# Kernel tuning notes

Measured on AMD Instinct MI355X. Metric: run time of the kernel, lower is better.

Reference implementation:

```python
import math
import jax, jax.numpy as jnp
from jax import lax

D_MODEL = 2048
BATCH = 1
SEQ = 16384
DEPTH = 4

HEAD_DIM = 128
N_HEADS_A = D_MODEL // HEAD_DIM
N_HEADS_B = D_MODEL // HEAD_DIM
N_KV_GROUPS = 4
HEADS_PER_GROUP = N_HEADS_B // N_KV_GROUPS
D_FF = 4 * D_MODEL
N_A_LAYERS = DEPTH // 2
N_B_LAYERS = DEPTH - N_A_LAYERS
Q_BLOCK = 128
CMP_BLOCK = 32
CMP_STRIDE = 16
CMP_HIDDEN = 256
SEL_BLOCK = 64
N_SELECTED = 16
SEL_RATIO = SEL_BLOCK // CMP_STRIDE
WINDOW = 512
N_BUCKETS = 32
REL_MAX_DIST = 2048
ALPHA = (2.0 * DEPTH) ** 0.25
BETA = (8.0 * DEPTH) ** -0.25
LN_EPS = 1e-5
FORCED_SCORE = 1e4
NEG_BIG = -1e30


def layer_norm(x, g, b):
    xf = x.astype(jnp.float32)
    mu = jnp.mean(xf, axis=-1, keepdims=True)
    var = jnp.mean(jnp.square(xf - mu), axis=-1, keepdims=True)
    y = (xf - mu) * lax.rsqrt(var + LN_EPS)
    return (y * g + b).astype(x.dtype)


def masked_softmax(logits, mask):
    logits = jnp.where(mask, logits, NEG_BIG)
    m = jnp.max(logits, axis=-1, keepdims=True)
    e = jnp.where(mask, jnp.exp(logits - m), 0.0)
    return e / jnp.maximum(jnp.sum(e, axis=-1, keepdims=True), 1e-30)


def rel_bucket(dist):
    n = jnp.maximum(dist, 0)
    exact = N_BUCKETS // 2
    nf = jnp.maximum(n, 1).astype(jnp.float32)
    large = exact + (jnp.log(nf / exact) / math.log(REL_MAX_DIST / exact) * (N_BUCKETS - exact)).astype(jnp.int32)
    large = jnp.minimum(large, N_BUCKETS - 1)
    return jnp.where(n < exact, n, large)


def sq_relu_mlp(x, w1, w2):
    return jnp.square(jax.nn.relu(x @ w1)) @ w2


def fox_attention(x, w_in, b_f, w_o):
    B, S, _ = x.shape
    H, dh = N_HEADS_A, HEAD_DIM
    proj = x @ w_in
    q = proj[..., :H * dh].reshape(B, S, H, dh).transpose(0, 2, 1, 3) * (dh ** -0.5)
    k = proj[..., H * dh:2 * H * dh].reshape(B, S, H, dh).transpose(0, 2, 1, 3)
    v = proj[..., 2 * H * dh:3 * H * dh].reshape(B, S, H, dh).transpose(0, 2, 1, 3)
    log_f = jax.nn.log_sigmoid((proj[..., 3 * H * dh:] + b_f).astype(jnp.float32))
    cum = jnp.cumsum(log_f, axis=1).transpose(0, 2, 1)
    key_pos = jnp.arange(S)

    def block(i):
        t0 = i * Q_BLOCK
        t = t0 + jnp.arange(Q_BLOCK)
        qb = lax.dynamic_slice_in_dim(q, t0, Q_BLOCK, axis=2)
        cb = lax.dynamic_slice_in_dim(cum, t0, Q_BLOCK, axis=2)
        logits = jnp.einsum('bhqd,bhkd->bhqk', qb, k).astype(jnp.float32) + (cb[..., :, None] - cum[..., None, :])
        p = masked_softmax(logits, key_pos[None, :] <= t[:, None])
        o = jnp.einsum('bhqk,bhkd->bqhd', p.astype(v.dtype), v)
        return o.reshape(B, Q_BLOCK, H * dh)

    out = lax.map(block, jnp.arange(S // Q_BLOCK))
    out = out.transpose(1, 0, 2, 3).reshape(B, S, H * dh)
    return out @ w_o


def compress_blocks(kv_raw, pos, w1, w2):
    B, G, S, dh = kv_raw.shape
    chunks = kv_raw.reshape(B, G, S // CMP_STRIDE, CMP_STRIDE, dh)
    blocks = jnp.concatenate([chunks[:, :, :-1], chunks[:, :, 1:]], axis=3) + pos
    flat = blocks.reshape(B, G, blocks.shape[2], CMP_BLOCK * dh)
    return jax.nn.gelu(flat @ w1) @ w2


def shared_kv(h, kv_w, cmp_pos_k, cmp_pos_v, cmp_k_w1, cmp_k_w2, cmp_v_w1, cmp_v_w2):
    B, S, _ = h.shape
    kv = (h @ kv_w).reshape(B, S, 6, N_KV_GROUPS, HEAD_DIM).transpose(2, 0, 3, 1, 4)
    k_cmp = compress_blocks(kv[0], cmp_pos_k, cmp_k_w1, cmp_k_w2)
    v_cmp = compress_blocks(kv[1], cmp_pos_v, cmp_v_w1, cmp_v_w2)
    return k_cmp, v_cmp, kv[2], kv[3], kv[4], kv[5]


def nsa_attention(x, w_in, w_o, rel_bias, k_cmp, v_cmp, k_sel, v_sel, k_win, v_win):
    B, S, _ = x.shape
    H, G, R, dh = N_HEADS_B, N_KV_GROUPS, HEADS_PER_GROUP, HEAD_DIM
    proj = x @ w_in
    q = proj[..., :H * dh].reshape(B, S, G, R, dh).transpose(0, 2, 3, 1, 4) * (dh ** -0.5)
    gates = jax.nn.sigmoid(proj[..., H * dh:].astype(jnp.float32)).reshape(B, S, H, 3).astype(x.dtype)
    n_cmp = k_cmp.shape[2]
    n_sel_blocks = S // SEL_BLOCK
    n_top = min(N_SELECTED, n_sel_blocks)
    table = rel_bias.T.reshape(G, R, N_BUCKETS)
    cmp_end = jnp.arange(n_cmp) * CMP_STRIDE + CMP_BLOCK - 1
    k_win_p = jnp.pad(k_win, ((0, 0), (0, 0), (WINDOW, 0), (0, 0)))
    v_win_p = jnp.pad(v_win, ((0, 0), (0, 0), (WINDOW, 0), (0, 0)))
    b_idx = jnp.arange(B)[:, None, None, None]
    g_idx = jnp.arange(G)[:, None, None, None][None]
    g_idx = g_idx.reshape(1, G, 1, 1)
    gi = jnp.arange(G).reshape(1, G, 1, 1, 1)
    ri = jnp.arange(R).reshape(1, 1, R, 1, 1)
    j_blk = jnp.arange(n_sel_blocks)

    def block(i):
        t0 = i * Q_BLOCK
        t = t0 + jnp.arange(Q_BLOCK)
        qb = lax.dynamic_slice_in_dim(q, t0, Q_BLOCK, axis=3)
        d_c = t[:, None] - cmp_end[None, :]
        lg = jnp.einsum('bgrqd,bgnd->bgrqn', qb, k_cmp).astype(jnp.float32) + table[:, :, rel_bucket(d_c)]
        p_cmp = masked_softmax(lg, d_c >= 0)
        o_cmp = jnp.einsum('bgrqn,bgnd->bgrqd', p_cmp.astype(v_cmp.dtype), v_cmp)
        imp = jnp.pad(jnp.sum(p_cmp, axis=2), ((0, 0), (0, 0), (0, 0), (1, 1)))
        imp_sel = imp[..., :-1].reshape(B, G, Q_BLOCK, n_sel_blocks, SEL_RATIO).sum(-1) + imp[..., SEL_RATIO::SEL_RATIO]
        blk_t = t // SEL_BLOCK
        forced = (j_blk[None, :] == 0) | (j_blk[None, :] == blk_t[:, None]) | (j_blk[None, :] == blk_t[:, None] - 1)
        valid = j_blk[None, :] <= blk_t[:, None]
        score = jnp.where(forced, FORCED_SCORE, jnp.where(valid, imp_sel, -1.0))
        _, top = lax.top_k(score, n_top)
        tok = (top[..., None] * SEL_BLOCK + jnp.arange(SEL_BLOCK)).reshape(B, G, Q_BLOCK, n_top * SEL_BLOCK)
        ks = k_sel[b_idx, g_idx, tok]
        vs = v_sel[b_idx, g_idx, tok]
        d_s = t[:, None] - tok
        lg = jnp.einsum('bgrqd,bgqld->bgrql', qb, ks).astype(jnp.float32) + table[gi, ri, rel_bucket(d_s)[:, :, None]]
        p = masked_softmax(lg, (d_s >= 0)[:, :, None])
        o_sel = jnp.einsum('bgrql,bgqld->bgrqd', p.astype(vs.dtype), vs)
        kw = lax.dynamic_slice_in_dim(k_win_p, t0, WINDOW + Q_BLOCK, axis=2)
        vw = lax.dynamic_slice_in_dim(v_win_p, t0, WINDOW + Q_BLOCK, axis=2)
        s = t0 - WINDOW + jnp.arange(WINDOW + Q_BLOCK)
        d_w = t[:, None] - s[None, :]
        mask_w = (s[None, :] >= 0) & (d_w >= 0) & (d_w < WINDOW)
        lg = jnp.einsum('bgrqd,bgkd->bgrqk', qb, kw).astype(jnp.float32) + table[:, :, rel_bucket(d_w)]
        p = masked_softmax(lg, mask_w)
        o_win = jnp.einsum('bgrqk,bgkd->bgrqd', p.astype(vw.dtype), vw)
        to_bqhd = lambda o: o.transpose(0, 3, 1, 2, 4).reshape(B, Q_BLOCK, H, dh)
        g = lax.dynamic_slice_in_dim(gates, t0, Q_BLOCK, axis=1)
        out = g[..., 0:1] * to_bqhd(o_cmp) + g[..., 1:2] * to_bqhd(o_sel) + g[..., 2:3] * to_bqhd(o_win)
        return out.reshape(B, Q_BLOCK, H * dh)

    out = lax.map(block, jnp.arange(S // Q_BLOCK))
    out = out.transpose(1, 0, 2, 3).reshape(B, S, H * dh)
    return out @ w_o


def setup_inputs(seed: int = 0) -> dict:
    key = jax.random.key(seed)
    ks = jax.random.split(key, 24)
    D, dh, G = D_MODEL, HEAD_DIM, N_KV_GROUPS
    nrm = lambda k, shape, scale: jax.random.normal(k, shape, jnp.float32) * scale
    x = nrm(ks[0], (BATCH, SEQ, D), 1.0)
    fox_w_in = jnp.concatenate([
        nrm(ks[1], (N_A_LAYERS, D, 2 * N_HEADS_A * dh), D ** -0.5),
        nrm(ks[2], (N_A_LAYERS, D, N_HEADS_A * dh), BETA * D ** -0.5),
        nrm(ks[3], (N_A_LAYERS, D, N_HEADS_A), D ** -0.5),
    ], axis=-1)
    fox_b_f = 2.0 + nrm(ks[4], (N_A_LAYERS, N_HEADS_A), 1.0)
    fox_w_o = nrm(ks[5], (N_A_LAYERS, D, D), BETA * D ** -0.5)
    nsa_w_in = nrm(ks[6], (N_B_LAYERS, D, N_HEADS_B * dh + 3 * N_HEADS_B), D ** -0.5)
    nsa_w_o = nrm(ks[7], (N_B_LAYERS, D, D), BETA * D ** -0.5)
    slot_scale = jnp.array([1.0, BETA, 1.0, BETA, 1.0, BETA], jnp.float32)[None, :, None]
    kv_w = (nrm(ks[8], (D, 6, G * dh), D ** -0.5) * slot_scale).reshape(D, 6 * G * dh)
    cmp_pos_k = nrm(ks[9], (CMP_BLOCK, dh), 0.1)
    cmp_pos_v = nrm(ks[10], (CMP_BLOCK, dh), 0.1)
    cmp_k_w1 = nrm(ks[11], (CMP_BLOCK * dh, CMP_HIDDEN), (CMP_BLOCK * dh) ** -0.5)
    cmp_k_w2 = nrm(ks[12], (CMP_HIDDEN, dh), CMP_HIDDEN ** -0.5)
    cmp_v_w1 = nrm(ks[13], (CMP_BLOCK * dh, CMP_HIDDEN), (CMP_BLOCK * dh) ** -0.5)
    cmp_v_w2 = nrm(ks[14], (CMP_HIDDEN, dh), CMP_HIDDEN ** -0.5)
    rel_bias = nrm(ks[15], (N_BUCKETS, N_HEADS_B), 0.5)
    mlp_w1 = nrm(ks[16], (DEPTH, D, D_FF), D ** -0.5)
    mlp_w2 = nrm(ks[17], (DEPTH, D_FF, D), BETA * D_FF ** -0.5)
    ln1_g = 1.0 + nrm(ks[18], (DEPTH, D), 0.02)
    ln1_b = nrm(ks[19], (DEPTH, D), 0.02)
    ln2_g = 1.0 + nrm(ks[20], (DEPTH, D), 0.02)
    ln2_b = nrm(ks[21], (DEPTH, D), 0.02)
    return {"x": x, "fox_w_in": fox_w_in, "fox_b_f": fox_b_f, "fox_w_o": fox_w_o,
            "nsa_w_in": nsa_w_in, "nsa_w_o": nsa_w_o, "kv_w": kv_w,
            "cmp_pos_k": cmp_pos_k, "cmp_pos_v": cmp_pos_v,
            "cmp_k_w1": cmp_k_w1, "cmp_k_w2": cmp_k_w2, "cmp_v_w1": cmp_v_w1, "cmp_v_w2": cmp_v_w2,
            "rel_bias": rel_bias, "mlp_w1": mlp_w1, "mlp_w2": mlp_w2,
            "ln1_g": ln1_g, "ln1_b": ln1_b, "ln2_g": ln2_g, "ln2_b": ln2_b}


def reference(x, fox_w_in, fox_b_f, fox_w_o, nsa_w_in, nsa_w_o, kv_w,
              cmp_pos_k, cmp_pos_v, cmp_k_w1, cmp_k_w2, cmp_v_w1, cmp_v_w2,
              rel_bias, mlp_w1, mlp_w2, ln1_g, ln1_b, ln2_g, ln2_b):
    h = x
    kv = None
    for layer in range(DEPTH):
        if layer < N_A_LAYERS:
            mix = fox_attention(h, fox_w_in[layer], fox_b_f[layer], fox_w_o[layer])
        else:
            b = layer - N_A_LAYERS
            mix = nsa_attention(h, nsa_w_in[b], nsa_w_o[b], rel_bias, *kv)
        h = layer_norm(ALPHA * h + mix, ln1_g[layer], ln1_b[layer])
        h = layer_norm(ALPHA * h + sq_relu_mlp(h, mlp_w1[layer], mlp_w2[layer]), ln2_g[layer], ln2_b[layer])
        if layer == N_A_LAYERS - 1:
            kv = shared_kv(h, kv_w, cmp_pos_k, cmp_pos_v, cmp_k_w1, cmp_k_w2, cmp_v_w1, cmp_v_w2)
    return h
```

## Files before the change

### kernel.hip

```cpp
#include <hip/hip_runtime.h>
#include <hip/hip_cooperative_groups.h>
#include <hip/hip_fp16.h>
#include <cstdio>
#include <cstdint>
namespace cg = cooperative_groups;
namespace pg8 {
#define PG8_LAS __attribute__((address_space(3)))
typedef unsigned short bf16_t;
typedef short bf16x8 __attribute__((ext_vector_type(8)));
typedef float f32x4 __attribute__((ext_vector_type(4)));
typedef unsigned u32x4 __attribute__((ext_vector_type(4)));
constexpr int BM = 256, BK = 64, HALF = 128, HTB = HALF * BK * 2  , STAGE_BYTES = 8 * HTB, NXCD = 8, WGM = 8;

__host__ __device__ __forceinline__ int lds_byte(int r, int c) { const int st = (r >> 4) * 2 + (c >> 5), rr = r & 15, cc = c & 31, ob = rr * 64 + cc * 2; return st * 1024 + (ob ^ (((ob >> 9) & 1) << 5)); }
__host__ __device__ __forceinline__ void stage_rc(int b, int& R, int& C) { const int st = b / 1024, sb = b % 1024, swz = sb ^ (((sb >> 9) & 1) << 5); R = (st >> 1) * 16 + swz / 64; C = (st & 1) * 32 + (swz % 64) / 2; }
__host__ __device__ __forceinline__ int perm32(int rho) { const int n = rho >> 4, i = rho & 15; return 8 * (i >> 2) + 4 * n + (i & 3); }

struct Unit { int pm, pn; };
struct Gemm { const bf16_t* A; const bf16_t* Bt; int M, N, K, lda; };

struct StaticOrder {
    int nM, nN, nwg, G, c;
    __host__ __device__ void init(int M, int N, int G_, int c_) { nM = M / BM; nN = N / BM; nwg = nM * nN; G = G_; c = c_; }
    __host__ __device__ bool next(int i, Unit& u) const {
        const long L = (long)i * G + c; if (L >= nwg) return false;
        int wgid = (int)L; { const int q = nwg / NXCD, r = nwg % NXCD, xcd = wgid % NXCD, off = wgid / NXCD; wgid = (xcd < r ? xcd * (q + 1) : r * (q + 1) + (xcd - r) * q) + off; }
        const int nig = WGM * nN, gid = wgid / nig, fm = gid * WGM, gsz = (nM - fm) < WGM ? (nM - fm) : WGM;
        u.pm = fm + ((wgid % nig) % gsz); u.pn = (wgid % nig) / gsz; return true;
    }
    __device__ __forceinline__ void a_ready(const Unit&) const {}
    __device__ __forceinline__ void done(const Unit&) const {}
};


__device__ __forceinline__ unsigned cvt_pk_bf16(float lo, float hi) { unsigned r; asm volatile("v_cvt_pk_bf16_f32 %0, %1, %2" : "=v"(r) : "v"(lo), "v"(hi)); return r; }
typedef float f32x2 __attribute__((ext_vector_type(2)));
template <class Epi, class Sched, bool ALIGN_EPI = false, bool SP2 = false>
__device__ __forceinline__ void gemm_phase(PG8_LAS unsigned char* lds, const Gemm g, const Sched& S, const Epi& E) {
    int tid_ = threadIdx.x; asm volatile("" : "+v"(tid_));
    const int tid = tid_, wid = __builtin_amdgcn_readfirstlane(tid >> 6), lane = tid & 63, wr = wid >> 2, wc = wid & 3, fr = lane & 15, fq = lane >> 4;
    const int K = g.K, nt = K / BK;
    unsigned voffA[2], voffB[2];
#pragma unroll
    for (int i = 0; i < 2; ++i) { int R, C; stage_rc(tid * 16 + i * 8192, R, C); const int Rb = Epi::PERM ? ((R & ~31) + perm32(R & 31)) : R;
        voffA[i] = (unsigned)(R * g.lda + C) * 2u; voffB[i] = (unsigned)(Rb * K + C) * 2u; }
    const size_t kstep = (size_t)(BK * 2);
    const size_t hstepB = (size_t)HALF * K * 2, hstepA = (size_t)HALF * g.lda * 2;
    const size_t tstepB = 2 * hstepB, tstepA = 2 * hstepA;
    const unsigned ldsw = (unsigned)wid * 1024u;
    const int aoff = lds_byte(wr * 64 + fr, fq * 8), boff = lds_byte(wc * 32 + fr, fq * 8);
#define PG8_SA(b, h) (((b) * 2 + (h)) * HTB)
#define PG8_SB(b, h) ((4 + (b) * 2 + (h)) * HTB)
#define PG8_STAGE(bufoff, gbase, voff) do { _Pragma("unroll") for (int _i = 0; _i < 2; ++_i) \
        __builtin_amdgcn_global_load_lds((const unsigned*)((const char*)(gbase) + (voff)[_i]), (PG8_LAS unsigned*)(lds + (bufoff) + ldsw + _i * 8192), 16, 0, 0); } while (0)
#define PG8_LDA(dst, b, h) do { _Pragma("unroll") for (int m = 0; m < 4; ++m) _Pragma("unroll") for (int k = 0; k < 2; ++k) dst[m][k] = *(const PG8_LAS bf16x8*)(lds + PG8_SA(b, h) + aoff + m * 2048 + k * 1024); } while (0)
#define PG8_LDB(dst, b, h) do { _Pragma("unroll") for (int n = 0; n < 2; ++n) _Pragma("unroll") for (int k = 0; k < 2; ++k) dst[n][k] = *(const PG8_LAS bf16x8*)(lds + PG8_SB(b, h) + boff + n * 2048 + k * 1024); } while (0)
#define PG8_MMA(ai, bj, At, Bt) do { __builtin_amdgcn_s_setprio(1); _Pragma("unroll") for (int m = 0; m < 4; ++m) _Pragma("unroll") for (int n = 0; n < 2; ++n) _Pragma("unroll") for (int k = 0; k < 2; ++k) \
        acc[ai][bj][m][n] = __builtin_amdgcn_mfma_f32_16x16x32_bf16(Bt[n][k], At[m][k], acc[ai][bj][m][n], 0, 0, 0); __builtin_amdgcn_s_setprio(0); } while (0)
#define PG8_WAIT_V(n) asm volatile("s_waitcnt vmcnt(" #n ")" ::: "memory")
#define PG8_WAIT_L(n) asm volatile("s_waitcnt lgkmcnt(" #n ")" ::: "memory")
#define PG8_BAR __builtin_amdgcn_s_barrier()
#define PG8_SCHED __builtin_amdgcn_sched_barrier(0)
    Unit cur, nxt; int ui = 0;
    if (!S.next(0, cur)) return;
    f32x4 acc[2][2][4][2];
#pragma unroll
    for (int a = 0; a < 2; ++a)
#pragma unroll
        for (int b = 0; b < 2; ++b)
#pragma unroll
// ... 88 lines not shown
constexpr size_t WS_WKV    = 100 * MiB;
constexpr size_t WS_W1     = 112 * MiB;
constexpr size_t WS_W2     = 240 * MiB;
constexpr size_t WS_WC1    = 368 * MiB;
constexpr size_t WS_HBF    = 372 * MiB;
constexpr size_t WS_PRE    = 436 * MiB;
constexpr size_t WS_A      = 564 * MiB;
constexpr size_t WS_KV     = 820 * MiB;
constexpr size_t WS_RAWK   = 916 * MiB;
constexpr size_t WS_RAWV   = 933 * MiB;
constexpr size_t WS_VT     = 950 * MiB;
constexpr size_t WS_CH     = 966 * MiB;
constexpr size_t WS_KC     = 970 * MiB;
constexpr size_t WS_VC     = 971 * MiB;
constexpr size_t WS_CUM    = 972 * MiB;
constexpr size_t WS_FLOG   = 973 * MiB;
constexpr size_t WS_GATE   = 974 * MiB;
constexpr size_t WS_LUT    = 977 * MiB;
constexpr size_t WS_CBP    = 977 * MiB + 256 * 1024;
constexpr size_t WS_CB     = 977 * MiB + 512 * 1024;
constexpr size_t WS_NRM    = 977 * MiB + 768 * 1024;
constexpr size_t WS_KF     = 978 * MiB;
constexpr size_t WS_BAR    = 994 * MiB;
constexpr size_t WS_END    = 995 * MiB;

constexpr int SHM_K = 16384, SHM_V = 16384;
constexpr int L_V = 0, L_K = 32768, L_WS = 65536, L_CK = 65536 + 2048, L_LUT = 69632, L_END = 69632 + 32768;
constexpr int LDS_BYTES = 147456;

__device__ __forceinline__ u32x4 pack8bf(f32x4 a, f32x4 b) { u32x4 w; w.x = cvt_pk_bf16(a[0], a[1]); w.y = cvt_pk_bf16(a[2], a[3]); w.z = cvt_pk_bf16(b[0], b[1]); w.w = cvt_pk_bf16(b[2], b[3]); return w; }
__device__ __forceinline__ float log_sigmoid_f(float x) { return fminf(x, 0.f) - log1pf(__expf(-fabsf(x))); }
__device__ __forceinline__ float sigmoid_f(float x) { return 1.f / (1.f + __expf(-x)); }
__device__ __forceinline__ float gelu_tanh_f(float x) { const float u = 0.7978845608028654f * (x + 0.044715f * x * x * x); const float t = 1.f - 2.f / (__expf(2.f * u) + 1.f); return 0.5f * x * (1.f + t); }

struct EpiFoxQKV {
    static constexpr bool PERM = true, AFTER_DRAIN = false;
    bf16_t* q; float* flog; const float* bfg;
    __device__ __forceinline__ void operator()(const f32x4 (&acc)[2][2][4][2], const Unit& u, int wr, int wc, int fr, int fq) const {
        const int row0 = u.pm * 256 + wr * 64 + fr; const int colt = u.pn * 256;
        if (colt < 6144) {
            const int t = colt >> 11; bf16_t* base = q + (size_t)t * ((size_t)S_ * DM); const float sc = t == 0 ? QSCALE : 1.f;
            const int c0 = colt - t * 2048 + wc * 32 + 8 * fq;
#pragma unroll
            for (int ai = 0; ai < 2; ++ai)
#pragma unroll
                for (int m = 0; m < 4; ++m) { bf16_t* rowp = base + (size_t)(row0 + ai * 128 + m * 16) * DM + c0;
// ... 74 lines not shown
struct EpiKV {
    static constexpr bool PERM = true, AFTER_DRAIN = false;
    bf16_t* kv; bf16_t* rawk; bf16_t* rawv; bf16_t* vt; bf16_t* kf;
    __device__ __forceinline__ void operator()(const f32x4 (&acc)[2][2][4][2], const Unit& u, int wr, int wc, int fr, int fq) const {
        const int row0 = u.pm * 256 + wr * 64 + fr;
#pragma unroll
        for (int bj = 0; bj < 2; ++bj) {
            const int cg_ = u.pn * 256 + bj * 128; const int slot = cg_ >> 9, g = (cg_ & 511) >> 7; const int d0 = wc * 32 + 8 * fq;
#pragma unroll
            for (int ai = 0; ai < 2; ++ai)
#pragma unroll
                for (int m = 0; m < 4; ++m) { const int row = row0 + ai * 128 + m * 16; const f32x4 a = acc[ai][bj][m][0], b = acc[ai][bj][m][1];
                    if (slot < 2) { bf16_t* dst = (slot == 0 ? rawk : rawv) + ((size_t)g * S_ + row) * 128 + d0; *(u32x4*)dst = pack8bf(a, b); }
                    else if (slot == 2) { const int blk = row >> 6, kin = row & 63;
                        *(u32x4*)(kf + ((size_t)((g * 256 + blk) * 16 + (kin >> 4) * 4 + wc)) * 512 + (fq * 16 + (kin & 15)) * 8) = pack8bf(a, b); }
                    else if (slot == 3) { const u32x4 w = pack8bf(a, b); const int blk = row >> 6, kin = row & 63, pos = vt_pos(kin & 31);
                        bf16_t* dst = vt + ((size_t)((g * 256 + blk) * 16 + (wc * 2 + (fq >> 1)) * 2 + (kin >> 5))) * 512 + ((pos >> 3) * 16 + (fq & 1) * 8) * 8 + (pos & 7);
                        dst[0] = (bf16_t)(w.x & 0xffffu); dst[8] = (bf16_t)(w.x >> 16); dst[16] = (bf16_t)(w.y & 0xffffu); dst[24] = (bf16_t)(w.y >> 16);
                        dst[32] = (bf16_t)(w.z & 0xffffu); dst[40] = (bf16_t)(w.z >> 16); dst[48] = (bf16_t)(w.w & 0xffffu); dst[56] = (bf16_t)(w.w >> 16); }
                    else { *(u32x4*)(kv + (size_t)row * NKV + cg_ + d0) = pack8bf(a, b); } }
        }
    }
};
struct EpiCmp1 {
    static constexpr bool PERM = true, AFTER_DRAIN = false;
    bf16_t* O; const float* bias;
    __device__ __forceinline__ void operator()(const f32x4 (&acc)[2][2][4][2], const Unit& u, int wr, int wc, int fr, int fq) const {
        const int row0 = u.pm * 256 + wr * 64 + fr; const int c0 = wc * 32 + 8 * fq;
#pragma unroll
        for (int bj = 0; bj < 2; ++bj) { const f32x4 b0 = *(const f32x4*)(bias + c0 + bj * 128), b1 = *(const f32x4*)(bias + c0 + bj * 128 + 4);
#pragma unroll
            for (int ai = 0; ai < 2; ++ai)
#pragma unroll
                for (int m = 0; m < 4; ++m) { f32x4 a = acc[ai][bj][m][0] + b0, b = acc[ai][bj][m][1] + b1;
#pragma unroll
                    for (int e = 0; e < 4; ++e) { a[e] = gelu_tanh_f(a[e]); b[e] = gelu_tanh_f(b[e]); }
                    *(u32x4*)(O + (size_t)(row0 + ai * 128 + m * 16) * 256 + c0 + bj * 128) = pack8bf(a, b); } }
    }
};

__device__ __forceinline__ unsigned f2bf(float f) { unsigned u = __builtin_bit_cast(unsigned, f); return (u + 0x7fffu + ((u >> 16) & 1u)) >> 16; }
__device__ __forceinline__ unsigned pk2(float lo, float hi) { return f2bf(lo) | (f2bf(hi) << 16); }
__device__ __forceinline__ float wave_sum(float v) {
#pragma unroll
    for (int o = 1; o < 64; o <<= 1) v += __shfl_xor(v, o);
    return v;
}
template <int CTRL> __device__ __forceinline__ float dppf(float v) { return __uint_as_float((unsigned)__builtin_amdgcn_update_dpp(0, (int)__float_as_uint(v), CTRL, 0xF, 0xF, true)); }
__device__ __forceinline__ float wave_max_fast(float v) {
    v = fmaxf(v, dppf<0xB1>(v)); v = fmaxf(v, dppf<0x4E>(v)); v = fmaxf(v, dppf<0x141>(v)); v = fmaxf(v, dppf<0x140>(v));
    const float a = __uint_as_float((unsigned)__builtin_amdgcn_readlane((int)__float_as_uint(v), 0)), b = __uint_as_float((unsigned)__builtin_amdgcn_readlane((int)__float_as_uint(v), 16));
    const float c = __uint_as_float((unsigned)__builtin_amdgcn_readlane((int)__float_as_uint(v), 32)), d = __uint_as_float((unsigned)__builtin_amdgcn_readlane((int)__float_as_uint(v), 48));
    return fmaxf(fmaxf(a, b), fmaxf(c, d));
}
__device__ __forceinline__ float wave_max(float v) {
#pragma unroll
    for (int o = 1; o < 64; o <<= 1) v = fmaxf(v, __shfl_xor(v, o));
    return v;
}
__device__ __forceinline__ void transpose_item(const float* W, int K, int ld, int ncols, bf16_t* WT, LAS float* scr, int item, int lane) {
    const int nblk = ncols / 32, kb = item / nblk, nb = item % nblk, k0 = 64 * kb, n0 = 32 * nb;
#pragma unroll 8
    for (int i = 0; i < 32; ++i) { const int kk = 2 * i + (lane >> 5); scr[kk * 33 + (lane & 31)] = W[(size_t)(k0 + kk) * ld + n0 + (lane & 31)]; }
    asm volatile("s_waitcnt lgkmcnt(0)" ::: "memory");
    const int c = lane & 7;
#pragma unroll
    for (int j = 0; j < 4; ++j) { const int n = (lane >> 3) + 8 * j; const LAS float* s = scr + (8 * c) * 33 + n;
        u32x4 o; o.x = pk2(s[0 * 33], s[1 * 33]); o.y = pk2(s[2 * 33], s[3 * 33]); o.z = pk2(s[4 * 33], s[5 * 33]); o.w = pk2(s[6 * 33], s[7 * 33]);
        *(u32x4*)(WT + (size_t)(n0 + n) * K + k0 + 8 * c) = o; }
    asm volatile("s_waitcnt lgkmcnt(0)" ::: "memory");
}
__device__ __forceinline__ int rel_bucket_dev(int n) {
    if (n < 16) return n;
    int lg = 16 + (int)(__logf((float)n / 16.0f) / 4.852030263919617f * 16.0f);
    return lg > 31 ? 31 : lg;
}
// ... 32 lines not shown
        const float v = r < 16 ? p->in[I_FOXWIN][(size_t)L * DM * 6160 + (size_t)k * 6160 + 6144 + r] : 0.f;
        ((bf16_t*)(ws + WS_WFOXIN))[(size_t)L * NFOX * DM + (size_t)(6144 + r) * DM + k] = (bf16_t)f2bf(v); }
    for (int i = gt; i < 2 * 256 * DM; i += NGT) { const int L = i / (256 * DM), r = (i / DM) % 256, k = i % DM;
        const float v = r < 48 ? p->in[I_NSAWIN][(size_t)L * DM * 2096 + (size_t)k * 2096 + 2048 + r] : 0.f;
        ((bf16_t*)(ws + WS_WNSAIN))[(size_t)L * NNSA * DM + (size_t)(2048 + r) * DM + k] = (bf16_t)f2bf(v); }
    { const f32x4* x4 = (const f32x4*)p->in[I_X]; u32x2* o = (u32x2*)(ws + WS_HBF);
      for (int i = gt; i < S_ * DM / 4; i += NGT) { const f32x4 v = x4[i]; u32x2 w; w.x = pk2(v[0], v[1]); w.y = pk2(v[2], v[3]); o[i] = w; } }
    { float* lut = (float*)(ws + WS_LUT);
      for (int i = gt; i < 16 * 2048; i += NGT) { const int h = i >> 11, d = i & 2047; lut[i] = p->in[I_RELB][rel_bucket_dev(d) * 16 + h]; } }
    { float* part = (float*)(ws + WS_CBP);
      for (int i = gt; i < 2 * 64 * 256; i += NGT) { const int mat = i / (64 * 256), ch = (i / 256) % 64, c = i % 256;
          const float* pos = p->in[mat ? I_POSV : I_POSK]; const float* w1 = p->in[mat ? I_CV1 : I_CK1]; float s = 0.f;
          for (int j = ch * 64; j < ch * 64 + 64; ++j) s += pos[j] * w1[(size_t)j * 256 + c];
          part[i] = s; } }
    if (gt < 64) ((unsigned*)(ws + WS_NRM))[gt] = 0u;
    { bf16_t* rk = (bf16_t*)(ws + WS_RAWK) + (size_t)4 * S_ * 128; bf16_t* rv = (bf16_t*)(ws + WS_RAWV) + (size_t)4 * S_ * 128;
      for (int i = gt; i < 32 * 128; i += NGT) { rk[i] = 0; rv[i] = 0; } }
}

__device__ __forceinline__ void ln_phase(const float* pre, const float* gam, const float* bet, float* h32, bf16_t* hbf) {
    int tid_ = threadIdx.x; asm volatile("" : "+v"(tid_));
    const int tid = tid_, lane = tid & 63, wave = tid >> 6;
    const int gw = blockIdx.x * 8 + wave, NGW = gridDim.x * 8;
    for (int row = gw; row < S_; row += NGW) {
        const f32x4* xr = (const f32x4*)(pre + (size_t)row * DM) + lane;
        f32x4 v[8]; float s = 0.f;
#pragma unroll
        for (int j = 0; j < 8; ++j) { v[j] = xr[64 * j]; s += (v[j][0] + v[j][1]) + (v[j][2] + v[j][3]); }
        const float mean = wave_sum(s) * (1.f / DM); float s2 = 0.f;
#pragma unroll
        for (int j = 0; j < 8; ++j) { v[j] = v[j] - mean; s2 += (v[j][0] * v[j][0] + v[j][1] * v[j][1]) + (v[j][2] * v[j][2] + v[j][3] * v[j][3]); }
        const float rstd = 1.f / sqrtf(wave_sum(s2) * (1.f / DM) + LN_EPS_);
        f32x4* o4 = (f32x4*)(h32 + (size_t)row * DM) + lane; u32x2* o2 = (u32x2*)(hbf + (size_t)row * DM) + lane;
#pragma unroll
        for (int j = 0; j < 8; ++j) { const f32x4 g4 = ((const f32x4*)gam)[lane + 64 * j], b4 = ((const f32x4*)bet)[lane + 64 * j];
            const f32x4 y = v[j] * rstd * g4 + b4; o4[64 * j] = y; u32x2 w; w.x = pk2(y[0], y[1]); w.y = pk2(y[2], y[3]); o2[64 * j] = w; }
    }
}

__device__ __forceinline__ void scan_phase(KP p, LAS unsigned char* lds, bool do_cbias, int layer) {
    int tid_ = threadIdx.x; asm volatile("" : "+v"(tid_));
    const int tid = tid_; unsigned char* ws = p->ws;
    if (blockIdx.x < 16) {
        const int h = blockIdx.x; const float* fl = (const float*)(ws + WS_FLOG); float* cum = (float*)(ws + WS_CUM) + (size_t)h * S_;
        LAS float* sh = (LAS float*)lds;
        float loc[32]; float tot = 0.f;
#pragma unroll
        for (int i = 0; i < 32; ++i) { loc[i] = fl[(size_t)(tid * 32 + i) * 16 + h]; }
#pragma unroll
        for (int i = 0; i < 32; ++i) { tot += loc[i]; loc[i] = tot; }
        sh[tid] = tot; __syncthreads();
        for (int off = 1; off < 512; off <<= 1) { const float v = tid >= off ? sh[tid - off] : 0.f; __syncthreads(); sh[tid] += v; __syncthreads(); }
        const float excl = sh[tid] - tot;
#pragma unroll
        for (int i = 0; i < 32; ++i) cum[tid * 32 + i] = excl + loc[i];
// ... 3 lines not shown
        const float* part = (const float*)(ws + WS_CBP); float* cb = (float*)(ws + WS_CB);
        const int mat = tid >> 8, c = tid & 255; float s = 0.f;
        for (int ch = 0; ch < 64; ++ch) s += part[(mat * 64 + ch) * 256 + c];
        cb[tid] = s; }
    } else {
        const int nb = (int)gridDim.x - 17, b = (int)blockIdx.x - 17;
        const int h = tid & 15; float mq = 0.f, mk = 0.f;
        const bf16_t* Q = (const bf16_t*)(ws + WS_A); const bf16_t* K = Q + (size_t)S_ * DM;
        for (int t = b * 32 + (tid >> 4); t < S_; t += nb * 32) {
            const u32x4* qp = (const u32x4*)(Q + (size_t)t * DM + h * 128); const u32x4* kp = (const u32x4*)(K + (size_t)t * DM + h * 128);
            float sq = 0.f, sk = 0.f;
#pragma unroll 4
            for (int i = 0; i < 16; ++i) { const u32x4 a = qp[i], c = kp[i];
#pragma unroll
                for (int e = 0; e < 4; ++e) { const float q0 = __uint_as_float(a[e] << 16), q1 = __uint_as_float(a[e] & 0xffff0000u), k0 = __uint_as_float(c[e] << 16), k1 = __uint_as_float(c[e] & 0xffff0000u);
                    sq += q0 * q0 + q1 * q1; sk += k0 * k0 + k1 * k1; } }
            mq = fmaxf(mq, sq); mk = fmaxf(mk, sk);
        }
        mq = fmaxf(mq, __shfl_xor(mq, 16)); mq = fmaxf(mq, __shfl_xor(mq, 32)); mk = fmaxf(mk, __shfl_xor(mk, 16)); mk = fmaxf(mk, __shfl_xor(mk, 32));
        if ((tid & 63) < 16) { unsigned* nr = (unsigned*)(ws + WS_NRM) + (layer * 16 + h) * 2; atomicMax(nr, __float_as_uint(mq)); atomicMax(nr + 1, __float_as_uint(mk)); }
    }
}

__device__ __forceinline__ void cmp2_phase(KP p) {
    int tid_ = threadIdx.x; asm volatile("" : "+v"(tid_));
    const int tid = tid_; unsigned char* ws = p->ws;
    const int rr = tid >> 7, d = tid & 127;
    for (int it = blockIdx.x; it < 2 * 1024; it += gridDim.x) {
        const int mat = it >> 10, row = (it & 1023) * 4 + rr;
        const bf16_t* hid = (const bf16_t*)(ws + WS_CH) + (size_t)mat * 4096 * 256 + (size_t)row * 256;
        const float* w2 = p->in[mat ? I_CV2 : I_CK2];
        float s = 0.f;
        for (int k = 0; k < 256; k += 2) { const unsigned hv = *(const unsigned*)(hid + k);
            s += __uint_as_float(hv << 16) * w2[k * 128 + d]; s += __uint_as_float(hv & 0xffff0000u) * w2[(k + 1) * 128 + d]; }
        if ((row & 1023) == 1023) s = 0.f;
        ((bf16_t*)(ws + (mat ? WS_VC : WS_KC)))[(size_t)row * 128 + d] = (bf16_t)f2bf(s);
    }
}

#define KSWZ(row, colB) ((row) * 256 + ((colB) ^ (((row) & 7) << 4)))
#define SBAR() __builtin_amdgcn_sched_barrier(0)
__device__ __forceinline__ int v_st(int k, int c) { const int kk = (k & ~0xC) | ((k & 4) << 1) | ((k & 8) >> 1); return ((kk >> 3) * 4 + (c >> 5)) * 512 + ((kk & 7) * 32 + (c & 31)) * 2; }
__device__ __forceinline__ int v_rd_base(int lane) { return ((lane & 3) << 3) | (((lane >> 2) & 3) << 6) | (((lane >> 4) & 1) << 5) | (((lane >> 5) & 1) << 8); }
constexpr int v_rd_off(int d0, int ks, int half) { return d0 * 512 + ks * 4096 + half * 2048; }
__device__ __forceinline__ int crow(int r, int hi) { return (r & 3) + 8 * (r >> 2) + 4 * hi; }

__device__ __forceinline__ void qkt(f32x16& p0, f32x16& p1, const LAS unsigned char* Kb, int r32, int hi, const bf16x8* qr) {
#pragma unroll
    for (int r = 0; r < 16; ++r) { p0[r] = 0.f; p1[r] = 0.f; }
    const LAS unsigned char* kb[4];
#pragma unroll
    for (int dd = 0; dd < 4; ++dd) kb[dd] = Kb + KSWZ(r32, (dd * 16 + hi * 8) * 2);
#pragma unroll
    for (int d0 = 0; d0 < 8; ++d0) { const LAS unsigned char* a = kb[d0 & 3] + (d0 >> 2) * 128;
        const bf16x8 b0 = *(const LAS bf16x8*)a;
        const bf16x8 b1 = *(const LAS bf16x8*)(a + 32 * 256);
        p0 = __builtin_amdgcn_mfma_f32_32x32x16_bf16(b0, qr[d0], p0, 0, 0, 0);
// ... 9 lines not shown
        o[d0] = __builtin_amdgcn_mfma_f32_32x32x16_bf16(pa2, (bf16x8){l2[0], l2[1], l2[2], l2[3], h2[0], h2[1], h2[2], h2[3]}, o[d0], 0, 0, 0);   \
        o[d0] = __builtin_amdgcn_mfma_f32_32x32x16_bf16(pa3, (bf16x8){l3[0], l3[1], l3[2], l3[3], h3[0], h3[1], h3[2], h3[3]}, o[d0], 0, 0, 0); } while (0)
    PV_D0(0); PV_D0(1); PV_D0(2); PV_D0(3);
#undef PV_D0
#undef TRRD
}
__device__ __forceinline__ void p_to_frags(const f32x16& p0, const f32x16& p1, bf16x8& pa0, bf16x8& pa1, bf16x8& pa2, bf16x8& pa3) {
#define PK4(P, B_, OUT) do { unsigned a0 = cvt_pk_bf16(P[B_+0], P[B_+1]), a1 = cvt_pk_bf16(P[B_+2], P[B_+3]);                          \
        unsigned b0 = cvt_pk_bf16(P[B_+4], P[B_+5]), b1 = cvt_pk_bf16(P[B_+6], P[B_+7]);                                             \
        auto r0 = __builtin_amdgcn_permlane32_swap(a0, b0, false, false); auto r1 = __builtin_amdgcn_permlane32_swap(a1, b1, false, false); \
        u32x4 w = {r0[0], r1[0], r0[1], r1[1]}; OUT = *reinterpret_cast<bf16x8*>(&w); } while (0)
    PK4(p0, 0, pa0); PK4(p0, 8, pa1); PK4(p1, 0, pa2); PK4(p1, 8, pa3);
#undef PK4
}
__device__ __forceinline__ float half_swap_max(float v) { auto rr = __builtin_amdgcn_permlane32_swap(__float_as_uint(v), __float_as_uint(v), false, false); return fmaxf(__uint_as_float(rr[0]), __uint_as_float(rr[1])); }
__device__ __forceinline__ float half_swap_sum(float v) { auto rr = __builtin_amdgcn_permlane32_swap(__float_as_uint(v), __float_as_uint(v), false, false); return __uint_as_float(rr[0]) + __uint_as_float(rr[1]); }
__device__ __forceinline__ float online_sm(f32x16& p0, f32x16& p1, float& m, float& l) {
    float pmax = p0[0];
#pragma unroll
    for (int r = 1; r < 16; ++r) pmax = fmaxf(pmax, p0[r]);
#pragma unroll
    for (int r = 0; r < 16; ++r) pmax = fmaxf(pmax, p1[r]);
    pmax = half_swap_max(pmax);
    const float mn = fmaxf(m, pmax); const float alpha = __builtin_amdgcn_exp2f((m - mn) * L2E); m = mn;
    const float mnL = -mn * L2E; float ps = 0.f;
#pragma unroll
    for (int r = 0; r < 16; ++r) { p0[r] = __builtin_amdgcn_exp2f(fmaf(p0[r], L2E, mnL)); p1[r] = __builtin_amdgcn_exp2f(fmaf(p1[r], L2E, mnL)); ps += p0[r] + p1[r]; }
    ps = half_swap_sum(ps);
    l = l * alpha + ps;
    return alpha;
}

struct FL {
    const bf16_t* K; const bf16_t* V; int kstride, vstride;
    int j_lo, j_hi;
    const float* cum; float cq;
    int t_lane, t_w0;
    const LAS float* lut;
    __half* imp;
};
template <int MODE>
__device__ __forceinline__ void flash_loop(LAS unsigned char* lds, const FL& a, const bf16x8* qr, float& m, float& l, f32x16* o, float inv_l) {
    int tid_ = threadIdx.x; asm volatile("" : "+v"(tid_));
    const int tid = tid_, wid = __builtin_amdgcn_readfirstlane(tid >> 6), lane = tid & 63, r32 = lane & 31, hi = lane >> 5;
    LAS unsigned char* V_lds = lds + L_V; LAS unsigned char* K_lds = lds + L_K;
    LAS float* al_l = (LAS float*)(lds + L_WS) + wid * 64 + 32;
    LAS float* ckb = (LAS float*)(lds + L_CK);
// ... 358 lines not shown
        if (nloc == 0u) { xcd_barrier_complete(bar, b.x, nloc, nx); b.st[0] = nloc; b.st[1] = nx; }
        const unsigned old = xb_add(&bar[XB_XSUB(b.x)], 1u);
        const unsigned gen = old / nloc;
        if (old + 1u == (gen + 1u) * nloc) {
            __builtin_amdgcn_fence(__ATOMIC_RELEASE, "agent");
            asm volatile("s_waitcnt vmcnt(0)" ::: "memory");
            const unsigned og = xb_add(&bar[XB_TOP], 1u);
            const unsigned tg = og / nx;
            if (og + 1u == (tg + 1u) * nx) xb_add(&bar[XB_TOPGEN], 1u);
            else XB_SPIN(xb_ld(&bar[XB_TOPGEN]) == tg, bar);
            __builtin_amdgcn_fence(__ATOMIC_ACQUIRE, "agent");
            xb_add(&bar[XB_XGEN(b.x)], 1u);
            asm volatile("s_waitcnt vmcnt(0)" ::: "memory");
        } else {
            XB_SPIN(xb_ld(&bar[XB_XGEN(b.x)]) == gen, bar);
            __builtin_amdgcn_fence(__ATOMIC_ACQUIRE, "agent");
            asm volatile("s_waitcnt vmcnt(0)" ::: "memory");
        }
    }
    __syncthreads();
}


#define RUN_GEMM(EpiT, epi, Aptr, Btptr, Mv, Nv, Kv, ldav, cidx) do { const pg8::Gemm g_{(Aptr), (Btptr), (Mv), (Nv), (Kv), (ldav)}; pg8::StaticOrder so_; so_.init((Mv), (Nv), (int)gridDim.x, (cidx)); \
        pg8::gemm_phase<EpiT, pg8::StaticOrder, true, true>(lds, g_, so_, (epi)); } while (0)

__global__ void __launch_bounds__(512, 2) mega_fwd(Params p_unused) {
    extern __shared__ __attribute__((aligned(16))) unsigned char lds_raw[];
    LAS unsigned char* lds = (LAS unsigned char*)lds_raw;
    cg::grid_group grid = cg::this_grid();
    const size_t SD = (size_t)S_ * DM;
#define WSP(off) (KARGS()->ws + (off))
    LAS unsigned* bst = (LAS unsigned*)(lds + LDS_BYTES - 16);
    if (threadIdx.x < 4) bst[threadIdx.x] = 0u;
    __syncthreads();
    (void)xcd_barrier_post((unsigned*)(KARGS()->ws + WS_BAR), (volatile LAS unsigned*)bst);
#define GSYNC() do { XcdBarrier b_; b_.bar = (unsigned*)(KARGS()->ws + WS_BAR); b_.x = xb_xcc_id(); b_.st = (volatile LAS unsigned*)bst; xcd_barrier(b_); } while (0)
    prologue(KARGS(), lds);
    grid.sync();
#pragma nounroll
    for (int L = 0; L < 4; ++L) {
        const int bid = (int)blockIdx.x, G = (int)gridDim.x;
        if (L < 2) {
            { KP p = KARGS(); unsigned char* ws = p->ws; bf16_t* A0 = (bf16_t*)(ws + WS_A);
              EpiFoxQKV E{A0, (float*)(ws + WS_FLOG), p->in[I_FOXBF] + L * 16};
              RUN_GEMM(EpiFoxQKV, E, (const bf16_t*)(ws + WS_HBF), (const bf16_t*)(ws + WS_WFOXIN) + (size_t)L * NFOX * DM, S_, NFOX, DM, DM, bid); }
            GSYNC();
            scan_phase(KARGS(), lds, L == 0, L);
            GSYNC();
            fox_attn_phase(KARGS(), lds, L);
            GSYNC();
        } else {
            if (L == 2) {
                { KP p = KARGS(); unsigned char* ws = p->ws;
                  EpiKV E{(bf16_t*)(ws + WS_KV), (bf16_t*)(ws + WS_RAWK), (bf16_t*)(ws + WS_RAWV), (bf16_t*)(ws + WS_VT), (bf16_t*)(ws + WS_KF)};
                  RUN_GEMM(EpiKV, E, (const bf16_t*)(ws + WS_HBF), (const bf16_t*)(ws + WS_WKV), S_, NKV, DM, DM, bid); }
                GSYNC();
#pragma nounroll
                for (int mat = 0; mat < 2; ++mat) { KP p = KARGS(); unsigned char* ws = p->ws;
                    EpiCmp1 E{(bf16_t*)(ws + WS_CH) + (size_t)mat * 4096 * 256, (const float*)(ws + WS_CB) + mat * 256};
                    RUN_GEMM(EpiCmp1, E, (const bf16_t*)(ws + (mat ? WS_RAWV : WS_RAWK)), (const bf16_t*)(ws + WS_WC1) + (size_t)mat * 256 * 4096, 4096, 256, 4096, 2048, (bid + G - 16 * mat) % G);
                }
                GSYNC();
                cmp2_phase(KARGS());
                GSYNC();
            }
            { KP p = KARGS(); unsigned char* ws = p->ws;
              EpiNsaQ E{(bf16_t*)(ws + WS_A), (float*)(ws + WS_GATE)};
              RUN_GEMM(EpiNsaQ, E, (const bf16_t*)(ws + WS_HBF), (const bf16_t*)(ws + WS_WNSAIN) + (size_t)(L - 2) * NNSA * DM, S_, NNSA, DM, DM, bid); }
            GSYNC();
            nsa_attn_phase(KARGS(), lds);
            GSYNC();
        }
        { KP p = KARGS(); unsigned char* ws = p->ws; bf16_t* A0 = (bf16_t*)(ws + WS_A);
          const float* hres = L == 0 ? p->in[I_X] : p->out;
          const bf16_t* attn = L < 2 ? A0 + 3 * SD : A0 + SD;
          const bf16_t* wo = L < 2 ? (const bf16_t*)(ws + WS_WFOXO) + (size_t)L * DM * DM : (const bf16_t*)(ws + WS_WNSAO) + (size_t)(L - 2) * DM * DM;
          EpiRes E{hres, (float*)(ws + WS_PRE)}; RUN_GEMM(EpiRes, E, attn, wo, S_, DM, DM, DM, bid); }
        GSYNC();
        { KP p = KARGS(); ln_phase((const float*)(p->ws + WS_PRE), p->in[I_LN1G] + L * DM, p->in[I_LN1B] + L * DM, p->out, (bf16_t*)(p->ws + WS_HBF)); }
        GSYNC();
        { KP p = KARGS(); unsigned char* ws = p->ws;
          EpiRelu2 E{(bf16_t*)(ws + WS_A)}; RUN_GEMM(EpiRelu2, E, (const bf16_t*)(ws + WS_HBF), (const bf16_t*)(ws + WS_W1) + (size_t)L * FF * DM, S_, FF, DM, DM, bid); }
        GSYNC();
        { KP p = KARGS(); unsigned char* ws = p->ws;
          EpiRes E{p->out, (float*)(ws + WS_PRE)}; RUN_GEMM(EpiRes, E, (const bf16_t*)(ws + WS_A), (const bf16_t*)(ws + WS_W2) + (size_t)L * DM * FF, S_, DM, FF, FF, bid); }
        GSYNC();
// ... 27 lines not shown
```

Measured before the change: 11.45 ms.

## Split-K compression GEMM, prefetch LayerNorm rows, and skip redundant softmax rescale

The K=4096 compression GEMM, which had only 32 output tiles per matrix, is now split into 8 K-chunks per matrix. Each chunk writes fp32 partials, and cmp2_phase sums them, adds the bias and applies GELU in LDS before the second projection. This exposes far more parallel work units in place of a small, K-serial GEMM, at the cost of extra fp32 partial traffic. The LayerNorm phase now prefetches the next row into registers and uses a DPP-based wave sum. Attention skips the running-max rescale when the new block max stays within a threshold of the current max, which lazily updates m.

```diff
diff --git a/kernel.hip b/kernel.hip
--- a/kernel.hip
+++ b/kernel.hip
@@ -17,7 +17,7 @@
 __host__ __device__ __forceinline__ int perm32(int rho) { const int n = rho >> 4, i = rho & 15; return 8 * (i >> 2) + 4 * n + (i & 3); }
 
 struct Unit { int pm, pn; };
-struct Gemm { const bf16_t* A; const bf16_t* Bt; int M, N, K, lda; };
+struct Gemm { const bf16_t* A; const bf16_t* Bt; int M, N, K, lda, ldb; };
 
 struct StaticOrder {
     int nM, nN, nwg, G, c;
@@ -43,9 +43,9 @@
     unsigned voffA[2], voffB[2];
 #pragma unroll
     for (int i = 0; i < 2; ++i) { int R, C; stage_rc(tid * 16 + i * 8192, R, C); const int Rb = Epi::PERM ? ((R & ~31) + perm32(R & 31)) : R;
-        voffA[i] = (unsigned)(R * g.lda + C) * 2u; voffB[i] = (unsigned)(Rb * K + C) * 2u; }
+        voffA[i] = (unsigned)(R * g.lda + C) * 2u; voffB[i] = (unsigned)(Rb * g.ldb + C) * 2u; }
     const size_t kstep = (size_t)(BK * 2);
-    const size_t hstepB = (size_t)HALF * K * 2, hstepA = (size_t)HALF * g.lda * 2;
+    const size_t hstepB = (size_t)HALF * g.ldb * 2, hstepA = (size_t)HALF * g.lda * 2;
     const size_t tstepB = 2 * hstepB, tstepA = 2 * hstepA;
     const unsigned ldsw = (unsigned)wid * 1024u;
     const int aoff = lds_byte(wr * 64 + fr, fq * 8), boff = lds_byte(wc * 32 + fr, fq * 8);
@@ -180,6 +180,7 @@
 constexpr size_t WS_NRM    = 977 * MiB + 768 * 1024;
 constexpr size_t WS_KF     = 978 * MiB;
 constexpr size_t WS_BAR    = 994 * MiB;
+constexpr size_t WS_CPART  = 436 * MiB;
 constexpr size_t WS_END    = 995 * MiB;
 
 constexpr int SHM_K = 16384, SHM_V = 16384;
@@ -300,20 +301,17 @@
         }
     }
 };
-struct EpiCmp1 {
+struct EpiPart {
     static constexpr bool PERM = true, AFTER_DRAIN = false;
-    bf16_t* O; const float* bias;
+    float* P;
     __device__ __forceinline__ void operator()(const f32x4 (&acc)[2][2][4][2], const Unit& u, int wr, int wc, int fr, int fq) const {
         const int row0 = u.pm * 256 + wr * 64 + fr; const int c0 = wc * 32 + 8 * fq;
 #pragma unroll
-        for (int bj = 0; bj < 2; ++bj) { const f32x4 b0 = *(const f32x4*)(bias + c0 + bj * 128), b1 = *(const f32x4*)(bias + c0 + bj * 128 + 4);
-#pragma unroll
-            for (int ai = 0; ai < 2; ++ai)
-#pragma unroll
-                for (int m = 0; m < 4; ++m) { f32x4 a = acc[ai][bj][m][0] + b0, b = acc[ai][bj][m][1] + b1;
-#pragma unroll
-                    for (int e = 0; e < 4; ++e) { a[e] = gelu_tanh_f(a[e]); b[e] = gelu_tanh_f(b[e]); }
-                    *(u32x4*)(O + (size_t)(row0 + ai * 128 + m * 16) * 256 + c0 + bj * 128) = pack8bf(a, b); } }
+        for (int ai = 0; ai < 2; ++ai)
+#pragma unroll
+            for (int m = 0; m < 4; ++m) { float* rowp = P + (size_t)(row0 + ai * 128 + m * 16) * 256 + c0;
+#pragma unroll
+                for (int bj = 0; bj < 2; ++bj) { *(f32x4*)(rowp + bj * 128) = acc[ai][bj][m][0]; *(f32x4*)(rowp + bj * 128 + 4) = acc[ai][bj][m][1]; } }
     }
 };
 
@@ -330,6 +328,12 @@
     const float a = __uint_as_float((unsigned)__builtin_amdgcn_readlane((int)__float_as_uint(v), 0)), b = __uint_as_float((unsigned)__builtin_amdgcn_readlane((int)__float_as_uint(v), 16));
     const float c = __uint_as_float((unsigned)__builtin_amdgcn_readlane((int)__float_as_uint(v), 32)), d = __uint_as_float((unsigned)__builtin_amdgcn_readlane((int)__float_as_uint(v), 48));
     return fmaxf(fmaxf(a, b), fmaxf(c, d));
+}
+__device__ __forceinline__ float wave_sum_fast(float v) {
+    v += dppf<0xB1>(v); v += dppf<0x4E>(v); v += dppf<0x141>(v); v += dppf<0x140>(v);
+    const float a = __uint_as_float((unsigned)__builtin_amdgcn_readlane((int)__float_as_uint(v), 0)), b = __uint_as_float((unsigned)__builtin_amdgcn_readlane((int)__float_as_uint(v), 16));
+    const float c = __uint_as_float((unsigned)__builtin_amdgcn_readlane((int)__float_as_uint(v), 32)), d = __uint_as_float((unsigned)__builtin_amdgcn_readlane((int)__float_as_uint(v), 48));
+    return (a + b) + (c + d);
 }
 __device__ __forceinline__ float wave_max(float v) {
 #pragma unroll
@@ -408,15 +412,22 @@
     int tid_ = threadIdx.x; asm volatile("" : "+v"(tid_));
     const int tid = tid_, lane = tid & 63, wave = tid >> 6;
     const int gw = blockIdx.x * 8 + wave, NGW = gridDim.x * 8;
+    f32x4 nx[8];
+    if (gw < S_) { const f32x4* xr = (const f32x4*)(pre + (size_t)gw * DM) + lane;
+#pragma unroll
+        for (int j = 0; j < 8; ++j) nx[j] = xr[64 * j]; }
+#pragma nounroll
     for (int row = gw; row < S_; row += NGW) {
-        const f32x4* xr = (const f32x4*)(pre + (size_t)row * DM) + lane;
         f32x4 v[8]; float s = 0.f;
 #pragma unroll
-        for (int j = 0; j < 8; ++j) { v[j] = xr[64 * j]; s += (v[j][0] + v[j][1]) + (v[j][2] + v[j][3]); }
-        const float mean = wave_sum(s) * (1.f / DM); float s2 = 0.f;
+        for (int j = 0; j < 8; ++j) { v[j] = nx[j]; s += (v[j][0] + v[j][1]) + (v[j][2] + v[j][3]); }
+        if (row + NGW < S_) { const f32x4* xr = (const f32x4*)(pre + (size_t)(row + NGW) * DM) + lane;
+#pragma unroll
+            for (int j = 0; j < 8; ++j) nx[j] = xr[64 * j]; }
+        const float mean = wave_sum_fast(s) * (1.f / DM); float s2 = 0.f;
 #pragma unroll
         for (int j = 0; j < 8; ++j) { v[j] = v[j] - mean; s2 += (v[j][0] * v[j][0] + v[j][1] * v[j][1]) + (v[j][2] * v[j][2] + v[j][3] * v[j][3]); }
-        const float rstd = 1.f / sqrtf(wave_sum(s2) * (1.f / DM) + LN_EPS_);
+        const float rstd = 1.f / sqrtf(wave_sum_fast(s2) * (1.f / DM) + LN_EPS_);
         f32x4* o4 = (f32x4*)(h32 + (size_t)row * DM) + lane; u32x2* o2 = (u32x2*)(hbf + (size_t)row * DM) + lane;
 #pragma unroll
         for (int j = 0; j < 8; ++j) { const f32x4 g4 = ((const f32x4*)gam)[lane + 64 * j], b4 = ((const f32x4*)bet)[lane + 64 * j];
@@ -466,17 +477,26 @@
     }
 }
 
-__device__ __forceinline__ void cmp2_phase(KP p) {
+__device__ __forceinline__ void cmp2_phase(KP p, LAS unsigned char* lds) {
     int tid_ = threadIdx.x; asm volatile("" : "+v"(tid_));
     const int tid = tid_; unsigned char* ws = p->ws;
     const int rr = tid >> 7, d = tid & 127;
+    LAS float* hid = (LAS float*)lds;
     for (int it = blockIdx.x; it < 2 * 1024; it += gridDim.x) {
-        const int mat = it >> 10, row = (it & 1023) * 4 + rr;
-        const bf16_t* hid = (const bf16_t*)(ws + WS_CH) + (size_t)mat * 4096 * 256 + (size_t)row * 256;
+        const int mat = it >> 10, row0 = (it & 1023) * 4;
+        const float* part = (const float*)(ws + WS_CPART) + (size_t)mat * 8 * 4096 * 256; const float* cb = (const float*)(ws + WS_CB) + mat * 256;
+        __syncthreads();
+#pragma unroll
+        for (int i = 0; i < 2; ++i) { const int e = tid + 512 * i, r_ = e >> 8, k = e & 255; float s = cb[k];
+#pragma unroll
+            for (int c = 0; c < 8; ++c) s += part[((size_t)c * 4096 + row0 + r_) * 256 + k];
+            hid[e] = gelu_tanh_f(s); }
+        __syncthreads();
+        const int row = row0 + rr;
         const float* w2 = p->in[mat ? I_CV2 : I_CK2];
         float s = 0.f;
-        for (int k = 0; k < 256; k += 2) { const unsigned hv = *(const unsigned*)(hid + k);
-            s += __uint_as_float(hv << 16) * w2[k * 128 + d]; s += __uint_as_float(hv & 0xffff0000u) * w2[(k + 1) * 128 + d]; }
+#pragma unroll 8
+        for (int k = 0; k < 256; ++k) s += hid[rr * 256 + k] * w2[k * 128 + d];
         if ((row & 1023) == 1023) s = 0.f;
         ((bf16_t*)(ws + (mat ? WS_VC : WS_KC)))[(size_t)row * 128 + d] = (bf16_t)f2bf(s);
     }
@@ -532,7 +552,8 @@
 #pragma unroll
     for (int r = 0; r < 16; ++r) pmax = fmaxf(pmax, p1[r]);
     pmax = half_swap_max(pmax);
-    const float mn = fmaxf(m, pmax); const float alpha = __builtin_amdgcn_exp2f((m - mn) * L2E); m = mn;
+    float mn = m, alpha = 1.f;
+    if (!__all(pmax <= m + 8.f)) { mn = fmaxf(m, pmax); alpha = __builtin_amdgcn_exp2f((m - mn) * L2E); m = mn; }
     const float mnL = -mn * L2E; float ps = 0.f;
 #pragma unroll
     for (int r = 0; r < 16; ++r) { p0[r] = __builtin_amdgcn_exp2f(fmaf(p0[r], L2E, mnL)); p1[r] = __builtin_amdgcn_exp2f(fmaf(p1[r], L2E, mnL)); ps += p0[r] + p1[r]; }
@@ -937,8 +958,9 @@
 }
 
 
-#define RUN_GEMM(EpiT, epi, Aptr, Btptr, Mv, Nv, Kv, ldav, cidx) do { const pg8::Gemm g_{(Aptr), (Btptr), (Mv), (Nv), (Kv), (ldav)}; pg8::StaticOrder so_; so_.init((Mv), (Nv), (int)gridDim.x, (cidx)); \
+#define RUN_GEMM2(EpiT, epi, Aptr, Btptr, Mv, Nv, Kv, ldav, ldbv, cidx) do { const pg8::Gemm g_{(Aptr), (Btptr), (Mv), (Nv), (Kv), (ldav), (ldbv)}; pg8::StaticOrder so_; so_.init((Mv), (Nv), (int)gridDim.x, (cidx)); \
         pg8::gemm_phase<EpiT, pg8::StaticOrder, true, true>(lds, g_, so_, (epi)); } while (0)
+#define RUN_GEMM(EpiT, epi, Aptr, Btptr, Mv, Nv, Kv, ldav, cidx) RUN_GEMM2(EpiT, epi, Aptr, Btptr, Mv, Nv, Kv, ldav, Kv, cidx)
 
 __global__ void __launch_bounds__(512, 2) mega_fwd(Params p_unused) {
     extern __shared__ __attribute__((aligned(16))) unsigned char lds_raw[];
@@ -972,12 +994,12 @@
                   RUN_GEMM(EpiKV, E, (const bf16_t*)(ws + WS_HBF), (const bf16_t*)(ws + WS_WKV), S_, NKV, DM, DM, bid); }
                 GSYNC();
 #pragma nounroll
-                for (int mat = 0; mat < 2; ++mat) { KP p = KARGS(); unsigned char* ws = p->ws;
-                    EpiCmp1 E{(bf16_t*)(ws + WS_CH) + (size_t)mat * 4096 * 256, (const float*)(ws + WS_CB) + mat * 256};
-                    RUN_GEMM(EpiCmp1, E, (const bf16_t*)(ws + (mat ? WS_RAWV : WS_RAWK)), (const bf16_t*)(ws + WS_WC1) + (size_t)mat * 256 * 4096, 4096, 256, 4096, 2048, (bid + G - 16 * mat) % G);
+                for (int idx = 0; idx < 16; ++idx) { KP p = KARGS(); unsigned char* ws = p->ws; const int mat = idx >> 3, ch = idx & 7;
+                    EpiPart E{(float*)(ws + WS_CPART) + (size_t)idx * 4096 * 256};
+                    RUN_GEMM2(EpiPart, E, (const bf16_t*)(ws + (mat ? WS_RAWV : WS_RAWK)) + ch * 512, (const bf16_t*)(ws + WS_WC1) + (size_t)mat * 256 * 4096 + ch * 512, 4096, 256, 512, 2048, 4096, (bid + G - 16 * idx) % G);
                 }
                 GSYNC();
-                cmp2_phase(KARGS());
+                cmp2_phase(KARGS(), lds);
                 GSYNC();
             }
             { KP p = KARGS(); unsigned char* ws = p->ws;
```

New measurement: 11.15 ms. 2.6% less time.
